# Kernel optimization log

Measured on AMD Instinct MI355X. Metric: run time of the kernel, lower is better.

Reference implementation:

```python
import math
import jax
import jax.numpy as jnp
from jax import lax
import numpy as np

D_MODEL = 1024
BATCH = 16
SEQ = 4096
DEPTH = 4

CHUNK = 64
BLOCK_Q = 128
N_BRANCH = 4
HEAD_DIM = 64
BRANCH_HEADS = 4
BRANCH_WIDTH = BRANCH_HEADS * HEAD_DIM

LRU_WIDTH = BRANCH_WIDTH
LRU_BLOCKS = BRANCH_HEADS
LRU_BLOCK = LRU_WIDTH // LRU_BLOCKS
LRU_C = 8.0
CONV_W = 4
SB_HEADS = BRANCH_HEADS
SB_WIDTH = BRANCH_WIDTH
GDN_HEADS = BRANCH_HEADS
GDN_WIDTH = BRANCH_WIDTH
RW_HEADS = BRANCH_HEADS
RW_WIDTH = BRANCH_WIDTH
W_LORA = 32
A_LORA = 32
G_LORA = 64
RW_LN_EPS = 64e-5
FFN_DIM = 2816
FFN_CONV_W = 3
EPS = 1e-6

LRU_IN = (LRU_WIDTH, LRU_WIDTH)
SB_IN = (SB_WIDTH, SB_WIDTH, SB_WIDTH)
GDN_IN = (GDN_WIDTH, GDN_WIDTH, GDN_WIDTH, GDN_WIDTH, GDN_HEADS, GDN_HEADS)
RW_IN = (RW_WIDTH, RW_WIDTH, RW_WIDTH, W_LORA, A_LORA, G_LORA)
MIXER_IN = (sum(LRU_IN), sum(SB_IN), sum(GDN_IN), sum(RW_IN))
IN_DIM = sum(MIXER_IN)


def _split(t, widths):
    cuts = [int(v) for v in np.cumsum(widths)[:-1]]
    return jnp.split(t, cuts, axis=-1)


def rms_norm(x, g):
    xf = x.astype(jnp.float32)
    y = xf * lax.rsqrt(jnp.mean(xf * xf, axis=-1, keepdims=True) + EPS)
    return (y * g.astype(jnp.float32)).astype(x.dtype)


def l2_normalize(t):
    return t * lax.rsqrt(jnp.sum(t * t, axis=-1, keepdims=True) + EPS)


def causal_depthwise_conv(x, w):
    width, seq = w.shape[0], x.shape[1]
    xp = jnp.pad(x, ((0, 0), (width - 1, 0), (0, 0)))
    return sum(xp[:, j:j + seq] * w[j] for j in range(width))


def token_shift(x):
    return jnp.pad(x, ((0, 0), (1, 0), (0, 0)))[:, :-1]


def rg_lru_branch(p, conv_w, conv_b, w_r, b_r, w_i, b_i, lam):
    bsz, seq, _ = p.shape
    x_in, y_in = _split(p, LRU_IN)
    u = (causal_depthwise_conv(x_in, conv_w) + conv_b).astype(jnp.float32)
    ub = u.reshape(bsz, seq, LRU_BLOCKS, LRU_BLOCK)
    r = jax.nn.sigmoid(jnp.einsum('bsne,nef->bsnf', ub, w_r.astype(jnp.float32)).reshape(bsz, seq, LRU_WIDTH) + b_r)
    i = jax.nn.sigmoid(jnp.einsum('bsne,nef->bsnf', ub, w_i.astype(jnp.float32)).reshape(bsz, seq, LRU_WIDTH) + b_i)
    log_a = -LRU_C * r * jax.nn.softplus(-lam.astype(jnp.float32))
    a = jnp.exp(log_a)
    b = jnp.sqrt(-jnp.expm1(2.0 * log_a)) * (i * u)

    def combine(e1, e2):
        return (e1[0] * e2[0], e2[0] * e1[1] + e2[1])

    _, h = lax.associative_scan(combine, (a, b), axis=1)
    return (h * jax.nn.gelu(y_in.astype(jnp.float32))).astype(p.dtype)


def stick_breaking_branch(p):
    bsz, seq, _ = p.shape
    q, k, v = [t.reshape(bsz, seq, SB_HEADS, HEAD_DIM).astype(jnp.float32) for t in _split(p, SB_IN)]
    scale = HEAD_DIM ** -0.5
    blocks = []
    for blk in range(seq // BLOCK_Q):
        start, end = blk * BLOCK_Q, (blk + 1) * BLOCK_Q
        z = jnp.einsum('bqhd,bshd->bhqs', q[:, start:end], k[:, :end]) * scale
        t_pos = start + jnp.arange(BLOCK_Q)
        s_pos = jnp.arange(end)
        past = s_pos[None, :] < t_pos[:, None]
        neg_log_keep = jnp.where(past, jax.nn.softplus(z), 0.0)
        between = lax.cumsum(neg_log_keep, axis=3, reverse=True) - neg_log_keep
        weight = jnp.where(past, jnp.exp(jax.nn.log_sigmoid(z) - between), 0.0)
        blocks.append(jnp.einsum('bhqs,bshd->bqhd', weight, v[:, :end]))
    return jnp.concatenate(blocks, axis=1).reshape(bsz, seq, SB_WIDTH).astype(p.dtype)


def chunked_gated_delta_rule(q, k, v, g, beta):
    bsz, seq, nh, dk = q.shape
    dv = v.shape[-1]
    nc = seq // CHUNK

    def chunks(t):
        return t.reshape(bsz, nc, CHUNK, nh, t.shape[-1]).transpose(0, 3, 1, 2, 4)

    q, k, v = chunks(q), chunks(k), chunks(v)
    g = g.reshape(bsz, nc, CHUNK, nh).transpose(0, 3, 1, 2)
    beta = beta.reshape(bsz, nc, CHUNK, nh).transpose(0, 3, 1, 2)
    G = jnp.cumsum(g, axis=-1)
    pos = jnp.arange(CHUNK)
    incl = pos[:, None] >= pos[None, :]
    strict = pos[:, None] > pos[None, :]
    decay = jnp.exp(jnp.where(incl, G[..., :, None] - G[..., None, :], -jnp.inf))
    k_beta = k * beta[..., None]
    lower = jnp.where(strict, jnp.einsum('bhnid,bhnjd->bhnij', k_beta, k) * decay, 0.0)
    rhs = jnp.concatenate([v * beta[..., None], k_beta * jnp.exp(G)[..., None]], axis=-1)
    sol = lax.linalg.triangular_solve(lower + jnp.eye(CHUNK, dtype=lower.dtype), rhs,
                                      left_side=True, lower=True, unit_diagonal=True)
    u_intra, w_state = sol[..., :dv], sol[..., dv:]
    qk = jnp.einsum('bhnid,bhnjd->bhnij', q, k) * decay
    q_dec = q * jnp.exp(G)[..., None]
    G_last = G[..., -1:]
    k_dec = k * jnp.exp(G_last - G)[..., None]
    chunk_decay = jnp.exp(G_last[..., 0])

    def step(state, inp):
        u_i, w_i, qk_i, qd_i, kd_i, cd_i = inp
        u = u_i - jnp.einsum('bhik,bhkv->bhiv', w_i, state)
        o = jnp.einsum('bhik,bhkv->bhiv', qd_i, state) + jnp.einsum('bhij,bhjv->bhiv', qk_i, u)
        state = state * cd_i[..., None, None] + jnp.einsum('bhjk,bhjv->bhkv', kd_i, u)
        return state, o

    xs = tuple(jnp.moveaxis(t, 2, 0) for t in (u_intra, w_state, qk, q_dec, k_dec, chunk_decay))
    _, o = lax.scan(step, jnp.zeros((bsz, nh, dk, dv), q.dtype), xs)
    return o.transpose(1, 0, 3, 2, 4).reshape(bsz, seq, nh, dv)


def gated_deltanet_branch(p, conv_w, a_log, dt_bias, norm_g):
    bsz, seq, _ = p.shape
    q, k, v, z, a_in, b_in = _split(p, GDN_IN)
    qkv = jax.nn.silu(causal_depthwise_conv(jnp.concatenate([q, k, v], axis=-1), conv_w)).astype(jnp.float32)

    def heads(t):
        return t.reshape(bsz, seq, GDN_HEADS, HEAD_DIM)

    q, k, v = [heads(t) for t in jnp.split(qkv, 3, axis=-1)]
    q = l2_normalize(q) * (HEAD_DIM ** -0.5)
    k = l2_normalize(k)
    beta = jax.nn.sigmoid(b_in.astype(jnp.float32))
    g = -jnp.exp(a_log.astype(jnp.float32)) * jax.nn.softplus(a_in.astype(jnp.float32) + dt_bias.astype(jnp.float32))
    o = chunked_gated_delta_rule(q, k, v, g, beta)
    o = o * lax.rsqrt(jnp.mean(o * o, axis=-1, keepdims=True) + EPS) * norm_g.astype(jnp.float32)
    o = o * jax.nn.silu(heads(z.astype(jnp.float32)))
    return o.reshape(bsz, seq, GDN_WIDTH).astype(p.dtype)


def rwkv7_scan(r, w, k, v, kk, a):
    bsz, _, nh, hd = r.shape

    def step(state, inp):
        r_t, w_t, k_t, v_t, kk_t, a_t = inp
        sa = jnp.einsum('bhvk,bhk->bhv', state, -kk_t)
        state = (state * w_t[:, :, None, :] + sa[..., None] * (kk_t * a_t)[:, :, None, :]
                 + v_t[..., None] * k_t[:, :, None, :])
        return state, jnp.einsum('bhvk,bhk->bhv', state, r_t)

    xs = tuple(jnp.moveaxis(t, 1, 0) for t in (r, w, k, v, kk, a))
    _, y = lax.scan(step, jnp.zeros((bsz, nh, hd, hd), r.dtype), xs)
    return jnp.moveaxis(y, 0, 1)


def rwkv7_branch(p, mu, w0, w_up, a0, a_up, g_up, k_k, k_a, r_k, ln_g, ln_b):
    bsz, seq, _ = p.shape
    pf = p.astype(jnp.float32)
    pf = pf + (token_shift(pf) - pf) * mu
    r, k, v, xw, xa, xg = _split(pf, RW_IN)
    w_log = -jax.nn.softplus(-(w0 + jnp.tanh(xw) @ w_up)) - 0.5
    decay = jnp.exp(-jnp.exp(w_log))
    a = jax.nn.sigmoid(a0 + xa @ a_up)
    gate = jax.nn.sigmoid(xg) @ g_up

    def heads(t):
        return t.reshape(bsz, seq, RW_HEADS, HEAD_DIM)

    kk = l2_normalize(heads(k * k_k))
    k = k * (1.0 + (a - 1.0) * k_a)
    r_h, k_h, v_h = heads(r), heads(k), heads(v)
    y = rwkv7_scan(r_h, heads(decay), k_h, v_h, kk, heads(a))
    mean = jnp.mean(y, axis=-1, keepdims=True)
    var = jnp.mean(jnp.square(y - mean), axis=-1, keepdims=True)
    y = ((y - mean) * lax.rsqrt(var + RW_LN_EPS)).reshape(bsz, seq, RW_WIDTH) * ln_g + ln_b
    bonus = jnp.sum(r_h * k_h * r_k, axis=-1, keepdims=True) * v_h
    return ((y + bonus.reshape(bsz, seq, RW_WIDTH)) * gate).astype(p.dtype)


def conv_ffn(h, w_gate, w_up, conv_w, w_down):
    a = causal_depthwise_conv(h @ w_gate, conv_w)
    return (jax.nn.gelu(a) * (h @ w_up)) @ w_down


def setup_inputs(seed: int = 0) -> dict:
    key = jax.random.key(seed)
    keys = iter(jax.random.split(key, 64))
    f32 = jnp.float32
    L, D = DEPTH, D_MODEL

    def nrm(shape, scale):
        return jax.random.normal(next(keys), shape, f32) * scale

    def uni(shape, lo, hi):
        return jax.random.uniform(next(keys), shape, f32, lo, hi)

    x = nrm((BATCH, SEQ, D), 1.0)
    c = nrm((BATCH, D), 1.0)
    s = uni((L, LRU_WIDTH), 0.9, 0.999) ** (1.0 / LRU_C)
    lru_lambda = jnp.log(s) - jnp.log1p(-s)
    dt = jnp.exp(uni((L, GDN_HEADS), math.log(1e-3), math.log(1e-1)))
    gdn_dt_bias = dt + jnp.log(-jnp.expm1(-dt))
    return {
        'x': x,
        'c': c,
        'norm1_g': 1.0 + nrm((L, D), 0.02),
        'norm2_g': 1.0 + nrm((L, D), 0.02),
        'final_g': 1.0 + nrm((D,), 0.02),
        'w_ada': nrm((L, D, 6 * D), D ** -0.5),
        'b_ada': nrm((L, 6 * D), 0.02),
        'w_in': nrm((L, D, IN_DIM), D ** -0.5),
        'lru_conv_w': nrm((L, CONV_W, LRU_WIDTH), CONV_W ** -0.5),
        'lru_conv_b': nrm((L, LRU_WIDTH), 0.02),
        'lru_w_r': nrm((L, LRU_BLOCKS, LRU_BLOCK, LRU_BLOCK), LRU_BLOCK ** -0.5),
        'lru_b_r': nrm((L, LRU_WIDTH), 0.02),
        'lru_w_i': nrm((L, LRU_BLOCKS, LRU_BLOCK, LRU_BLOCK), LRU_BLOCK ** -0.5),
        'lru_b_i': nrm((L, LRU_WIDTH), 0.02),
        'lru_lambda': lru_lambda,
        'gdn_conv_w': nrm((L, CONV_W, 3 * GDN_WIDTH), CONV_W ** -0.5),
        'gdn_a_log': jnp.log(uni((L, GDN_HEADS), 1.0, 16.0)),
        'gdn_dt_bias': gdn_dt_bias,
        'gdn_norm_g': 1.0 + nrm((L, HEAD_DIM), 0.02),
        'rw_mu': uni((L, sum(RW_IN)), 0.0, 1.0),
        'rw_w0': uni((L, RW_WIDTH), -6.0, -1.0),
        'rw_w_up': nrm((L, W_LORA, RW_WIDTH), W_LORA ** -0.5),
        'rw_a0': nrm((L, RW_WIDTH), 0.1),
        'rw_a_up': nrm((L, A_LORA, RW_WIDTH), A_LORA ** -0.5),
        'rw_g_up': nrm((L, G_LORA, RW_WIDTH), G_LORA ** -0.5),
        'rw_k_k': 0.85 + nrm((L, RW_WIDTH), 0.05),
        'rw_k_a': 1.0 + nrm((L, RW_WIDTH), 0.05),
        'rw_r_k': nrm((L, RW_HEADS, HEAD_DIM), 0.1),
# ... rest of the reference not shown
```

## Files before the change

### kernel.hip

```cpp
#include <hip/hip_runtime.h>
#include <hip/hip_cooperative_groups.h>
#include <cstdio>
namespace cg = cooperative_groups;

typedef unsigned short bf16_t;
typedef short bf16x8 __attribute__((ext_vector_type(8)));
typedef short s16x4 __attribute__((ext_vector_type(4)));
typedef float f32x4 __attribute__((ext_vector_type(4)));
typedef float f32x16 __attribute__((ext_vector_type(16)));
typedef unsigned u32x4 __attribute__((ext_vector_type(4)));
#define DI __device__ __forceinline__

constexpr int NTOK = 65536, DM = 1024, SEQ = 4096, PSTR = 3328, FFN = 2816, AUS = 5632;
constexpr int C_LRU_X = 0, C_LRU_Y = 256, C_SB_Q = 512, C_SB_K = 768, C_SB_V = 1024;
constexpr int C_GDN_Q = 1280, C_GDN_Z = 2048, C_GDN_A = 2304, C_GDN_B = 2308, C_RW = 2312;
constexpr float EPSF = 1e-6f;
#ifndef MASK
#define MASK 0x1ffff
#endif
#ifndef REP_M1
#define REP_M1 1
#endif
#ifndef REP_M2
#define REP_M2 1
// ... 34 lines not shown
       I_GCW, I_GAL, I_GDT, I_GNG, I_RMU, I_RW0, I_RWUP, I_RA0, I_RAUP, I_RGUP, I_RKK, I_RKA, I_RRK, I_RLG, I_RLB,
       I_WBR, I_WGATE, I_BGATE, I_WOUT, I_FWG, I_FWU, I_FCW, I_FWD };

DI float bf2f(bf16_t v) { return __uint_as_float(((unsigned)v) << 16); }
DI unsigned pack2(float lo, float hi) { unsigned r; asm("v_cvt_pk_bf16_f32 %0, %1, %2" : "=v"(r) : "v"(lo), "v"(hi)); return r; }
DI bf16_t f2bf(float x) { return (bf16_t)(pack2(x, x) & 0xffffu); }
DI float sigmoidf_(float x) { return 1.f / (1.f + __expf(-x)); }
DI float softplusf_(float x) { return fmaxf(x, 0.f) + __logf(1.f + __expf(-fabsf(x))); }
DI float siluf_(float x) { return x / (1.f + __expf(-x)); }
DI float geluf_(float x) { float u = 0.7978845608f * (x + 0.044715f * x * x * x); return x / (1.f + __expf(-2.f * u)); }
DI float tanhf_(float x) { return 1.f - 2.f / (1.f + __expf(2.f * x)); }
DI float wave_sum(float x) {
#pragma unroll
  for (int o = 32; o >= 1; o >>= 1) x += __shfl_xor(x, o);
  return x;
}
template <int CTRL> DI float dppf(float x) { return __int_as_float(__builtin_amdgcn_update_dpp(0, __float_as_int(x), CTRL, 0xf, 0xf, true)); }
DI float reduce8(float x) { x += dppf<0xB1>(x); x += dppf<0x4E>(x); x += dppf<0x141>(x); return x; }
DI f32x16 mfma32(bf16x8 a, bf16x8 b, f32x16 c) { return __builtin_amdgcn_mfma_f32_32x32x16_bf16(a, b, c, 0, 0, 0); }
DI f32x4 mfma16(bf16x8 a, bf16x8 b, f32x4 c) { return __builtin_amdgcn_mfma_f32_16x16x32_bf16(a, b, c, 0, 0, 0); }
DI int crow(int i, int h) { return (i & 3) + 8 * (i >> 2) + 4 * h; }

DI float modv(const float* modp, const float* bada, int l, int b, int idx) {
  const float* q = modp + ((size_t)(l * 16 + b)) * 6144 + idx;
  const size_t ks = (size_t)4 * 16 * 6144;
  return bada[l * 6144 + idx] + q[0] + q[ks] + q[2 * ks] + q[3 * ks];
}

DI int otid() { int t = threadIdx.x; asm volatile("" : "+v"(t)); return t; }
DI int obid() { int b = blockIdx.x; asm volatile("" : "+s"(b)); return b; }
DI void phase_mod(const Params& p, char* smem) {
  float* sm = (float*)smem;
  float* modp = (float*)(p.ws + OFF_MODP);
  const int tid = otid();
  if (obid() == 0 && tid < 64) ((unsigned*)(p.ws + OFF_CTR))[tid] = 0u;
  for (int item = obid(); item < 192; item += gridDim.x) {
    const int l = item / 48, rem = item % 48, jb = rem >> 2, kq = rem & 3;
    for (int i = 0; i < 8; ++i) {
      int e = tid + 512 * i; int b = e >> 8, k = e & 255;
      float cv = p.in[I_C][b * 1024 + kq * 256 + k];
      sm[e] = siluf_(cv);
    }
    __syncthreads();
    float acc[16];
#pragma unroll
    for (int b = 0; b < 16; ++b) acc[b] = 0.f;
    const float* wp = p.in[I_WADA] + ((size_t)l * 1024 + kq * 256) * 6144 + jb * 512 + tid;
    for (int k = 0; k < 256; k += 4) {
      float w0 = wp[(size_t)k * 6144], w1 = wp[(size_t)(k + 1) * 6144], w2 = wp[(size_t)(k + 2) * 6144], w3 = wp[(size_t)(k + 3) * 6144];
#pragma unroll
      for (int b = 0; b < 16; ++b) {
        f32x4 cv = *(const f32x4*)(sm + b * 256 + k);
        acc[b] += cv[0] * w0 + cv[1] * w1 + cv[2] * w2 + cv[3] * w3;
      }
    }
#pragma unroll
    for (int b = 0; b < 16; ++b) modp[((size_t)((kq * 4 + l) * 16 + b)) * 6144 + jb * 512 + tid] = acc[b];
    __syncthreads();
  }
}

DI void conv_tile(const float* src, bf16_t* dst, int K, int N, int k0, int n0, char* smem) {
  float* tile = (float*)smem;
  const int tid = otid();
#pragma unroll
  for (int it = 0; it < 2; ++it) {
    int kr = (tid >> 4) + 32 * it, nc = (tid & 15) * 4;
    f32x4 v = {0.f, 0.f, 0.f, 0.f};
    if (n0 + nc < N) v = *(const f32x4*)(src + (size_t)(k0 + kr) * N + n0 + nc);
    tile[kr * 65 + nc] = v[0]; tile[kr * 65 + nc + 1] = v[1]; tile[kr * 65 + nc + 2] = v[2]; tile[kr * 65 + nc + 3] = v[3];
  }
  __syncthreads();
  {
    int n = tid >> 3, kc = (tid & 7) * 8;
    unsigned o[4];
#pragma unroll
    for (int e = 0; e < 4; ++e) o[e] = pack2(tile[(kc + 2 * e) * 65 + n], tile[(kc + 2 * e + 1) * 65 + n]);
    uint4 ov = {o[0], o[1], o[2], o[3]};
    *(uint4*)(dst + (size_t)(n0 + n) * K + k0 + kc) = ov;
  }
  __syncthreads();
}

DI void phase_convert(const Params& p, int l, char* smem) {
  for (int t = obid(); t < 4480; t += gridDim.x) {
    const float* src; bf16_t* dst; int K, N, Npad, tt = t;
    if (tt < 832) { src = p.in[I_WIN] + (size_t)l * 1024 * 3208; dst = (bf16_t*)(p.ws + OFF_WIN); K = 1024; N = 3208; Npad = 3328; }
    else if ((tt -= 832) < 1024) { int br = tt >> 8; tt &= 255; src = p.in[I_WGATE] + ((size_t)l * 4 + br) * 1048576; dst = (bf16_t*)(p.ws + OFF_WG) + (size_t)br * 1048576; K = 1024; N = 1024; Npad = 1024; }
    else if ((tt -= 1024) < 256) { int br = tt >> 6; tt &= 63; src = p.in[I_WBR] + ((size_t)l * 4 + br) * 262144; dst = (bf16_t*)(p.ws + OFF_WBR) + (size_t)br * 262144; K = 256; N = 1024; Npad = 1024; }
    else if ((tt -= 256) < 256) { src = p.in[I_WOUT] + (size_t)l * 1048576; dst = (bf16_t*)(p.ws + OFF_WO); K = 1024; N = 1024; Npad = 1024; }
    else if ((tt -= 256) < 704) { src = p.in[I_FWG] + (size_t)l * 1024 * 2816; dst = (bf16_t*)(p.ws + OFF_WF); K = 1024; N = 2816; Npad = 2816; }
    else if ((tt -= 704) < 704) { src = p.in[I_FWU] + (size_t)l * 1024 * 2816; dst = (bf16_t*)(p.ws + OFF_WF) + (size_t)2816 * 1024; K = 1024; N = 2816; Npad = 2816; }
    else { tt -= 704; src = p.in[I_FWD] + (size_t)l * 2816 * 1024; dst = (bf16_t*)(p.ws + OFF_WD); K = 2816; N = 1024; Npad = 1024; }
    const int nNt = Npad >> 6;
    const int kt = tt / nNt, nt = tt % nNt;
    conv_tile(src, dst, K, N, kt * 64, nt * 64, smem);
  }
}

DI void phase_norm(const Params& p, const float* xin, const float* g, int l, int scale_idx, int shift_idx, bf16_t* hout, float* fout) {
  const float* modp = (const float*)(p.ws + OFF_MODP);
  const int lane = otid() & 63, wv = otid() >> 6;
  const int nw = gridDim.x * 8;
  const int rows_per = 32;
  for (int chunk = obid() * 8 + wv; chunk < NTOK / 32; chunk += nw) {
  const int row0 = chunk * rows_per;
  const int b = row0 / SEQ;
  f32x4 gv[4], sc[4], sh[4];
#pragma unroll
  for (int j = 0; j < 4; ++j) {
    int c = lane * 4 + 256 * j;
    gv[j] = *(const f32x4*)(g + c);
    if (hout) {
#pragma unroll
      for (int e = 0; e < 4; ++e) {
        sc[j][e] = 1.f + modv(modp, p.in[I_BADA], l, b, scale_idx + c + e);
        sh[j][e] = modv(modp, p.in[I_BADA], l, b, shift_idx + c + e);
      }
    }
  }
  for (int rr = 0; rr < rows_per; ++rr) {
    const size_t row = (size_t)row0 + rr;
    f32x4 xv[4]; float ss = 0.f;
#pragma unroll
    for (int j = 0; j < 4; ++j) {
      xv[j] = *(const f32x4*)(xin + row * DM + lane * 4 + 256 * j);
      ss += xv[j][0] * xv[j][0] + xv[j][1] * xv[j][1] + xv[j][2] * xv[j][2] + xv[j][3] * xv[j][3];
    }
    ss = wave_sum(ss);
    const float rs = rsqrtf(ss * (1.f / 1024.f) + EPSF);
#pragma unroll
    for (int j = 0; j < 4; ++j) {
      f32x4 y = xv[j] * rs * gv[j];
      if (hout) {
        y = y * sc[j] + sh[j];
        uint2 o = {pack2(y[0], y[1]), pack2(y[2], y[3])};
        *(uint2*)(hout + row * DM + lane * 4 + 256 * j) = o;
      } else {
        *(f32x4*)(fout + row * DM + lane * 4 + 256 * j) = y;
      }
    }
  }
  }
}

#define PG_LAS __attribute__((address_space(3)))
namespace pg {
constexpr int BM = 256, BK = 64, HALF = 128, HTB = HALF * BK * 2, NXCD = 8, WGM = 8;
DI int lds_byte(int r, int c) { const int st = (r >> 4) * 2 + (c >> 5), rr = r & 15, cc = c & 31, ob = rr * 64 + cc * 2; return st * 1024 + (ob ^ (((ob >> 9) & 1) << 5)); }
DI void stage_rc(int b, int& R, int& C) { const int st = b / 1024, sb = b % 1024, swz = sb ^ (((sb >> 9) & 1) << 5); R = (st >> 1) * 16 + swz / 64; C = (st & 1) * 32 + (swz % 64) / 2; }
DI int perm32(int rho) { const int n = rho >> 4, i = rho & 15; return 8 * (i >> 2) + 4 * n + (i & 3); }
struct Unit { int pm, pn; int aux; long ao, bo; };
template <int REP> struct Order {
  int nM, nN, nwg, G, c; long astep, bstep;
  DI void init(int M, int N, int G_, int c_, long astep_ = 0, long bstep_ = 0) { nM = M / BM; nN = N / BM; nwg = nM * nN; G = G_; c = c_; astep = astep_; bstep = bstep_; }
  DI bool next(int i, Unit& u) const {
    const int ti = i / REP, aux = i % REP;
    const long L = (long)ti * G + c; if (L >= nwg) return false;
    int wgid = (int)L; { const int q = nwg / NXCD, r = nwg % NXCD, xcd = wgid % NXCD, off = wgid / NXCD; wgid = (xcd < r ? xcd * (q + 1) : r * (q + 1) + (xcd - r) * q) + off; }
    const int nig = WGM * nN, gid = wgid / nig, fm = gid * WGM, gsz = (nM - fm) < WGM ? (nM - fm) : WGM;
    u.pm = fm + ((wgid % nig) % gsz); u.pn = (wgid % nig) / gsz; u.aux = aux; u.ao = aux * astep; u.bo = aux * bstep; return true;
  }
};
DI unsigned cvt_pk_bf16(float lo, float hi) { unsigned r; asm volatile("v_cvt_pk_bf16_f32 %0, %1, %2" : "=v"(r) : "v"(lo), "v"(hi)); return r; }

template <class Epi, class Sched>
DI void gemm_phase(PG_LAS unsigned char* lds, const bf16_t* Ag, int lda, const bf16_t* Bg, int K, const Sched& S, const Epi& E) {
  const int tid = otid(), wid = __builtin_amdgcn_readfirstlane(tid >> 6), lane = tid & 63, wr = wid >> 2, wc = wid & 3, fr = lane & 15, fq = lane >> 4;
  const int nt = K / BK;
  unsigned voffA[2], voffB[2];
#pragma unroll
  for (int i = 0; i < 2; ++i) { int R, C; stage_rc(tid * 16 + i * 8192, R, C); const int Rb = Epi::PERM ? ((R & ~31) + perm32(R & 31)) : R;
    voffA[i] = (unsigned)(R * lda + C) * 2u; voffB[i] = (unsigned)(Rb * K + C) * 2u; }
  const size_t kstep = (size_t)(BK * 2);
  const size_t hstepA = (size_t)HALF * lda * 2, hstepB = (size_t)HALF * K * 2;
  const size_t tstepA = 2 * hstepA, tstepB = 2 * hstepB;
  const unsigned ldsw = (unsigned)wid * 1024u;
  const int aoff = lds_byte(wr * 64 + fr, fq * 8), boff = lds_byte(wc * 32 + fr, fq * 8);
#define PG_SA(b, h) (((b) * 2 + (h)) * HTB)
#define PG_SB(b, h) ((4 + (b) * 2 + (h)) * HTB)
#define PG_STAGE(bufoff, gbase, voff) do { _Pragma("unroll") for (int _i = 0; _i < 2; ++_i) \
    __builtin_amdgcn_global_load_lds((const unsigned*)((const char*)(gbase) + (voff)[_i]), (PG_LAS unsigned*)(lds + (bufoff) + ldsw + _i * 8192), 16, 0, 0); } while (0)
#define PG_LDA(dst, b, h) do { _Pragma("unroll") for (int m = 0; m < 4; ++m) _Pragma("unroll") for (int k = 0; k < 2; ++k) dst[m][k] = *(const PG_LAS bf16x8*)(lds + PG_SA(b, h) + aoff + m * 2048 + k * 1024); } while (0)
#define PG_LDB(dst, b, h) do { _Pragma("unroll") for (int n = 0; n < 2; ++n) _Pragma("unroll") for (int k = 0; k < 2; ++k) dst[n][k] = *(const PG_LAS bf16x8*)(lds + PG_SB(b, h) + boff + n * 2048 + k * 1024); } while (0)
#define PG_MMA(ai, bj, At, Bt) do { __builtin_amdgcn_s_setprio(1); _Pragma("unroll") for (int m = 0; m < 4; ++m) _Pragma("unroll") for (int n = 0; n < 2; ++n) _Pragma("unroll") for (int k = 0; k < 2; ++k) \
    acc[ai][bj][m][n] = __builtin_amdgcn_mfma_f32_16x16x32_bf16(Bt[n][k], At[m][k], acc[ai][bj][m][n], 0, 0, 0); __builtin_amdgcn_s_setprio(0); } while (0)
#define PG_WAIT_V(n) asm volatile("s_waitcnt vmcnt(" #n ")" ::: "memory")
#define PG_WAIT_L(n) asm volatile("s_waitcnt lgkmcnt(" #n ")" ::: "memory")
#define PG_BAR __builtin_amdgcn_s_barrier()
#define PG_SCHED __builtin_amdgcn_sched_barrier(0)
  Unit cur, nxt; int ui = 0;
  if (!S.next(0, cur)) return;
  f32x4 acc[2][2][4][2];
#pragma unroll
  for (int a = 0; a < 2; ++a)
#pragma unroll
    for (int b = 0; b < 2; ++b)
#pragma unroll
      for (int m = 0; m < 4; ++m)
#pragma unroll
        for (int n = 0; n < 2; ++n) acc[a][b][m][n] = (f32x4){0.f, 0.f, 0.f, 0.f};
  bf16x8 At[4][2], B0[2][2], B1[2][2];
  const char* cA = (const char*)Ag + (size_t)cur.pm * tstepA + cur.ao; const char* cB = (const char*)Bg + (size_t)cur.pn * tstepB + cur.bo;
  PG_STAGE(PG_SB(0, 0), cB, voffB); PG_STAGE(PG_SA(0, 0), cA, voffA); PG_STAGE(PG_SB(0, 1), cB + hstepB, voffB); PG_STAGE(PG_SA(0, 1), cA + hstepA, voffA);
  if (wr == 1) PG_BAR;
  PG_WAIT_V(4); PG_BAR;
  PG_STAGE(PG_SB(1, 0), cB + kstep, voffB); PG_STAGE(PG_SA(1, 0), cA + kstep, voffA); PG_STAGE(PG_SB(1, 1), cB + hstepB + kstep, voffB);
  PG_WAIT_V(6); PG_BAR;
  for (;;) {
    const bool has_next = S.next(ui + 1, nxt);
    const char* nA = has_next ? (const char*)Ag + (size_t)nxt.pm * tstepA + nxt.ao : cA; const char* nB = has_next ? (const char*)Bg + (size_t)nxt.pn * tstepB + nxt.bo : cB;
#pragma unroll 1
    for (int t = 0; t < nt; t += 2) {
      const bool last = (t == nt - 2);
      const char* a1 = cA + (size_t)(t + 1) * kstep;
      const char* a2 = last ? nA : cA + (size_t)(t + 2) * kstep; const char* b2 = last ? nB : cB + (size_t)(t + 2) * kstep;
      const char* a3 = a2 + kstep; const char* b3 = b2 + kstep;
      PG_LDB(B0, 0, 0); PG_SCHED; PG_LDA(At, 0, 0); PG_STAGE(PG_SA(1, 1), a1 + hstepA, voffA);
      PG_WAIT_L(8); PG_BAR; PG_WAIT_L(0); PG_MMA(0, 0, At, B0); PG_BAR; PG_SCHED;
      PG_LDB(B1, 0, 1); PG_STAGE(PG_SB(0, 0), b2, voffB);
      PG_BAR; PG_WAIT_L(0); PG_MMA(0, 1, At, B1); PG_BAR;
      PG_LDA(At, 0, 1); PG_STAGE(PG_SA(0, 0), a2, voffA);
      PG_BAR; PG_WAIT_L(0); PG_MMA(1, 0, At, B0); PG_BAR; PG_SCHED;
      PG_STAGE(PG_SB(0, 1), b2 + hstepB, voffB);
      PG_WAIT_V(6); PG_BAR; PG_MMA(1, 1, At, B1); PG_BAR;
      PG_LDB(B0, 1, 0); PG_SCHED; PG_LDA(At, 1, 0); PG_STAGE(PG_SA(0, 1), a2 + hstepA, voffA);
      PG_WAIT_L(8); PG_BAR; PG_WAIT_L(0); PG_MMA(0, 0, At, B0); PG_BAR; PG_SCHED;
      PG_LDB(B1, 1, 1); PG_STAGE(PG_SB(1, 0), b3, voffB);
      PG_BAR; PG_WAIT_L(0); PG_MMA(0, 1, At, B1); PG_BAR;
      PG_LDA(At, 1, 1); PG_STAGE(PG_SA(1, 0), a3, voffA);
      PG_BAR; PG_WAIT_L(0); PG_MMA(1, 0, At, B0); PG_BAR; PG_SCHED;
      PG_STAGE(PG_SB(1, 1), b3 + hstepB, voffB);
      PG_WAIT_V(6); PG_BAR; PG_MMA(1, 1, At, B1); PG_BAR;
    }
    E(acc, cur, wr, wc, fr, fq);
    if (!has_next) break;
#pragma unroll
    for (int a = 0; a < 2; ++a)
#pragma unroll
      for (int b = 0; b < 2; ++b)
#pragma unroll
        for (int m = 0; m < 4; ++m)
#pragma unroll
          for (int n = 0; n < 2; ++n) acc[a][b][m][n] = (f32x4){0.f, 0.f, 0.f, 0.f};
    cur = nxt; cA = nA; cB = nB; ++ui;
  }
  PG_WAIT_V(0);
  if (wr == 0) PG_BAR;
  PG_BAR;
#undef PG_SA
#undef PG_SB
#undef PG_STAGE
#undef PG_LDA
#undef PG_LDB
#undef PG_MMA
#undef PG_WAIT_V
#undef PG_WAIT_L
#undef PG_BAR
#undef PG_SCHED
}

template <int ACT> struct EpiBf16 {
  static constexpr bool PERM = true;
  bf16_t* O; int ldc; const float* bias;
  DI void operator()(const f32x4 (&acc)[2][2][4][2], const Unit& u, int wr, int wc, int fr, int fq) const {
    const int row0 = u.pm * BM + wr * 64 + fr, col0 = u.pn * BM + wc * 32 + 8 * fq;
    f32x4 bv[2][2];
#pragma unroll
    for (int bj = 0; bj < 2; ++bj)
#pragma unroll
      for (int n = 0; n < 2; ++n) bv[bj][n] = ACT ? *(const f32x4*)(bias + col0 + bj * HALF + 4 * n) : (f32x4){0.f, 0.f, 0.f, 0.f};
#pragma unroll
    for (int ai = 0; ai < 2; ++ai)
#pragma unroll
      for (int m = 0; m < 4; ++m) { bf16_t* rowp = O + (size_t)(row0 + ai * HALF + m * 16) * ldc + col0;
#pragma unroll
        for (int bj = 0; bj < 2; ++bj) { f32x4 v0 = acc[ai][bj][m][0] + bv[bj][0], v1 = acc[ai][bj][m][1] + bv[bj][1];
          if (ACT) {
#pragma unroll
            for (int j = 0; j < 4; ++j) { v0[j] = sigmoidf_(v0[j]); v1[j] = sigmoidf_(v1[j]); } }
          u32x4 w; w.x = cvt_pk_bf16(v0[0], v0[1]); w.y = cvt_pk_bf16(v0[2], v0[3]); w.z = cvt_pk_bf16(v1[0], v1[1]); w.w = cvt_pk_bf16(v1[2], v1[3]);
          *(u32x4*)(rowp + bj * HALF) = w; } }
  }
};
struct EpiBranch {
  static constexpr bool PERM = true;
  bf16_t* MIX; const bf16_t* G;
  DI void operator()(const f32x4 (&acc)[2][2][4][2], const Unit& u, int wr, int wc, int fr, int fq) const {
    const int row0 = u.pm * BM + wr * 64 + fr, col0 = u.pn * BM + wc * 32 + 8 * fq;
#pragma unroll
    for (int ai = 0; ai < 2; ++ai)
#pragma unroll
      for (int m = 0; m < 4; ++m) {
        asm volatile("" ::: "memory");
        const size_t row = (size_t)(row0 + ai * HALF + m * 16);
        bf16_t* mp = MIX + row * DM + col0; const bf16_t* gp = G + row * 4096 + u.aux * 1024 + col0;
#pragma unroll
        for (int bj = 0; bj < 2; ++bj) {
          const bf16x8 gv = *(const bf16x8*)(gp + bj * HALF);
          float o[8];
#pragma unroll
          for (int j = 0; j < 4; ++j) { o[j] = bf2f((bf16_t)gv[j]) * acc[ai][bj][m][0][j]; o[4 + j] = bf2f((bf16_t)gv[4 + j]) * acc[ai][bj][m][1][j]; }
          if (u.aux > 0) {
            const bf16x8 mv = *(const bf16x8*)(mp + bj * HALF);
#pragma unroll
            for (int j = 0; j < 8; ++j) o[j] += bf2f((bf16_t)mv[j]);
          }
          u32x4 w; w.x = cvt_pk_bf16(o[0], o[1]); w.y = cvt_pk_bf16(o[2], o[3]); w.z = cvt_pk_bf16(o[4], o[5]); w.w = cvt_pk_bf16(o[6], o[7]);
          *(u32x4*)(mp + bj * HALF) = w;
        }
      }
  }
};
struct EpiResid {
  static constexpr bool PERM = false;
  const float* xold; float* xnew; const float* modp; const float* bada; int l, gate_idx;
  DI void operator()(const f32x4 (&acc)[2][2][4][2], const Unit& u, int wr, int wc, int fr, int fq) const {
    const int row0 = u.pm * BM + wr * 64 + fr, col0 = u.pn * BM + wc * 32 + 4 * fq;
    const int b = (u.pm * BM) / SEQ;
    f32x4 gv[2][2];
#pragma unroll
    for (int bj = 0; bj < 2; ++bj)
#pragma unroll
      for (int n = 0; n < 2; ++n)
#pragma unroll
        for (int j = 0; j < 4; ++j) gv[bj][n][j] = modv(modp, bada, l, b, gate_idx + col0 + bj * HALF + n * 16 + j);
#pragma unroll
    for (int ai = 0; ai < 2; ++ai)
#pragma unroll
      for (int m = 0; m < 4; ++m) { const size_t ro = (size_t)(row0 + ai * HALF + m * 16) * DM + col0;
#pragma unroll
        for (int bj = 0; bj < 2; ++bj)
#pragma unroll
          for (int n = 0; n < 2; ++n) {
            const f32x4 xo = *(const f32x4*)(xold + ro + bj * HALF + n * 16);
            *(f32x4*)(xnew + ro + bj * HALF + n * 16) = xo + gv[bj][n] * acc[ai][bj][m][n];
          } }
  }
};
struct EpiFfnAct {
  static constexpr bool PERM = true;
  bf16_t* ACT; const bf16_t* APRE; const float* cw;
  DI void operator()(const f32x4 (&acc)[2][2][4][2], const Unit& u, int wr, int wc, int fr, int fq) const {
    const int row0 = u.pm * BM + wr * 64 + fr, col0 = u.pn * BM + wc * 32 + 8 * fq;
#pragma unroll
    for (int ai = 0; ai < 2; ++ai)
#pragma unroll
      for (int m = 0; m < 4; ++m) {
        asm volatile("" ::: "memory");
        const int row = row0 + ai * HALF + m * 16; const int sp = row & (SEQ - 1);
        const bf16_t* ap = APRE + (size_t)row * FFN + col0;
        bf16_t* op = ACT + (size_t)row * FFN + col0;
#pragma unroll
        for (int bj = 0; bj < 2; ++bj) {
          const int c = bj * HALF;
          const bf16x8 z8 = {0, 0, 0, 0, 0, 0, 0, 0};
          const bf16x8 a0 = *(const bf16x8*)(ap + c);
          const bf16x8 a1 = sp >= 1 ? *(const bf16x8*)(ap - FFN + c) : z8;
          const bf16x8 a2 = sp >= 2 ? *(const bf16x8*)(ap - 2 * FFN + c) : z8;
          float o[8];
#pragma unroll
          for (int hh = 0; hh < 2; ++hh) {
            const f32x4 w0 = *(const f32x4*)(cw + col0 + c + 4 * hh), w1 = *(const f32x4*)(cw + FFN + col0 + c + 4 * hh), w2 = *(const f32x4*)(cw + 2 * FFN + col0 + c + 4 * hh);
#pragma unroll
            for (int j = 0; j < 4; ++j) {
              const float cv = w0[j] * bf2f((bf16_t)a2[4 * hh + j]) + w1[j] * bf2f((bf16_t)a1[4 * hh + j]) + w2[j] * bf2f((bf16_t)a0[4 * hh + j]);
              o[4 * hh + j] = geluf_(cv) * acc[ai][bj][m][hh][j];
            }
          }
          u32x4 w; w.x = cvt_pk_bf16(o[0], o[1]); w.y = cvt_pk_bf16(o[2], o[3]); w.z = cvt_pk_bf16(o[4], o[5]); w.w = cvt_pk_bf16(o[6], o[7]);
          *(u32x4*)(op + c) = w;
        }
      }
  }
};
}

DI void phase_ffn_act(const Params& p, int l) {
  bf16_t* AU = (bf16_t*)(p.ws + OFF_P);
  const float* cw = p.in[I_FCW] + (size_t)l * 3 * FFN;
  const int nthr = gridDim.x * NTHR;
  for (int run = obid() * NTHR + otid(); run < 1024 * 352; run += nthr) {
    const int ch = run / 352, j8 = run % 352, j0 = j8 * 8;
    float w0[8], w1[8], w2[8];
#pragma unroll
    for (int e = 0; e < 8; ++e) { w0[e] = cw[j0 + e]; w1[e] = cw[FFN + j0 + e]; w2[e] = cw[2 * FFN + j0 + e]; }
    const int t0 = ch * 64, s0 = t0 % SEQ;
    float a1[8], a2[8];
#pragma unroll
    for (int e = 0; e < 8; ++e) { a1[e] = 0.f; a2[e] = 0.f; }
    if (s0 > 0) {
      bf16x8 v1 = *(const bf16x8*)(AU + (size_t)(t0 - 1) * AUS + j0);
      bf16x8 v2 = *(const bf16x8*)(AU + (size_t)(t0 - 2) * AUS + j0);
#pragma unroll
      for (int e = 0; e < 8; ++e) { a1[e] = bf2f((bf16_t)v1[e]); a2[e] = bf2f((bf16_t)v2[e]); }
    }
    for (int t = t0; t < t0 + 64; ++t) {
      bf16x8 va = *(const bf16x8*)(AU + (size_t)t * AUS + j0);
      bf16x8 vu = *(const bf16x8*)(AU + (size_t)t * AUS + FFN + j0);
      float o[8];
#pragma unroll
      for (int e = 0; e < 8; ++e) {
        float a0 = bf2f((bf16_t)va[e]);
        float cv = w0[e] * a2[e] + w1[e] * a1[e] + w2[e] * a0;
        o[e] = geluf_(cv) * bf2f((bf16_t)vu[e]);
        a2[e] = a1[e]; a1[e] = a0;
      }
      uint4 ov = {pack2(o[0], o[1]), pack2(o[2], o[3]), pack2(o[4], o[5]), pack2(o[6], o[7])};
      *(uint4*)(AU + (size_t)t * AUS + FFN + j0) = ov;
    }
  }
}

DI float mixf(bf16_t cur, bf16_t prev, float mu) { const float c = bf2f(cur); return c + (bf2f(prev) - c) * mu; }
DI void rw_prep_item(const Params& p, int l, int item, char* smem) {
  const bf16_t* P = (const bf16_t*)(p.ws + OFF_P);
  bf16_t* RD = (bf16_t*)(p.ws + OFF_L);
  bf16_t* RKK = (bf16_t*)(p.ws + OFF_L + GSZ);
  bf16_t* RA = (bf16_t*)(p.ws + OFF_L + 2 * GSZ);
  bf16_t* RG = (bf16_t*)(p.ws + OFF_L + 3 * GSZ);
  float* BON = (float*)(p.ws + OFF_BON);
  const int b = item >> 6, ct = item & 63;
  const int tid = otid(), lane = tid & 63, wv = tid >> 6, hd = wv & 3, tp = wv >> 2;
  float* st = (float*)smem + wv * 128;
  const int hc = hd * 64 + lane;
  const float* mu = p.in[I_RMU] + (size_t)l * 896;
  float wup[32], aup[32], gup[64];
  {
    const float* wp = p.in[I_RWUP] + (size_t)l * 32 * 256 + hc;
    const float* ap = p.in[I_RAUP] + (size_t)l * 32 * 256 + hc;
    const float* gp = p.in[I_RGUP] + (size_t)l * 64 * 256 + hc;
    asm volatile("" : "+v"(wp), "+v"(ap), "+v"(gp));
#pragma unroll
    for (int j = 0; j < 32; ++j) { wup[j] = wp[j * 256]; aup[j] = ap[j * 256]; }
#pragma unroll
    for (int j = 0; j < 64; ++j) gup[j] = gp[j * 256];
  }
  const float w0c = p.in[I_RW0][l * 256 + hc], a0c = p.in[I_RA0][l * 256 + hc], kkc = p.in[I_RKK][l * 256 + hc],
              kac = p.in[I_RKA][l * 256 + hc], rkc = p.in[I_RRK][l * 256 + hc];
  const float mu_r = mu[hc], mu_k = mu[256 + hc], mu_1 = mu[768 + lane], mu_2 = mu[832 + lane];
  const size_t tok0 = (size_t)b * SEQ + ct * 64 + tp;
  bf16_t nx[8];
#define RWLOAD(i_)                                                                         \
  {                                                                                        \
    const bf16_t* pr_ = P + (tok0 + 2 * (i_)) * PSTR + C_RW;                               \
    nx[0] = pr_[hc]; nx[1] = pr_[256 + hc]; nx[2] = pr_[768 + lane]; nx[3] = pr_[832 + lane]; \
    if (ct * 64 + tp + 2 * (i_) > 0) {                                                     \
      const bf16_t* pp_ = pr_ - PSTR;                                                      \
      nx[4] = pp_[hc]; nx[5] = pp_[256 + hc]; nx[6] = pp_[768 + lane]; nx[7] = pp_[832 + lane]; \
    } else { nx[4] = 0; nx[5] = 0; nx[6] = 0; nx[7] = 0; }                                 \
  }
  RWLOAD(0);
#pragma unroll 1
  for (int i = 0; i < 32; ++i) {
    bf16_t cu[8];
#pragma unroll
    for (int e = 0; e < 8; ++e) cu[e] = nx[e];
    if (i + 1 < 32) RWLOAD(i + 1);
    const float r = mixf(cu[0], cu[4], mu_r), k = mixf(cu[1], cu[5], mu_k), m1 = mixf(cu[2], cu[6], mu_1), m2 = mixf(cu[3], cu[7], mu_2);
    __builtin_amdgcn_wave_barrier();
    st[lane] = lane < 32 ? tanhf_(m1) : m1;
    st[64 + lane] = sigmoidf_(m2);
    __builtin_amdgcn_wave_barrier();
    float wl = w0c, al = a0c, gt = 0.f;
#pragma unroll
    for (int j4 = 0; j4 < 8; ++j4) {
      const f32x4 tx = *(const f32x4*)(st + 4 * j4), xa = *(const f32x4*)(st + 32 + 4 * j4);
#pragma unroll
      for (int e = 0; e < 4; ++e) { wl += tx[e] * wup[4 * j4 + e]; al += xa[e] * aup[4 * j4 + e]; }
    }
#pragma unroll
    for (int j4 = 0; j4 < 16; ++j4) {
      const f32x4 sg = *(const f32x4*)(st + 64 + 4 * j4);
#pragma unroll
      for (int e = 0; e < 4; ++e) gt += sg[e] * gup[4 * j4 + e];
    }
    const float wlog = -softplusf_(-wl) - 0.5f;
    const float ee = __expf(wlog);
    const float dd = 1.f - __expf(-ee);
    const float a = sigmoidf_(al);
    const float kkr = k * kkc;
    const float kp = k * (1.f + (a - 1.f) * kac);
    const float ss = wave_sum(kkr * kkr);
    const float kk = kkr * rsqrtf(ss + EPSF);
    const float bn = wave_sum(r * kp * rkc);
    const size_t tok = tok0 + 2 * i;
    RD[tok * 256 + hc] = f2bf(dd); RKK[tok * 256 + hc] = f2bf(kk); RA[tok * 256 + hc] = f2bf(a); RG[tok * 256 + hc] = f2bf(gt);
    if (lane == 0) BON[tok * 4 + hd] = bn;
  }
#undef RWLOAD
}

DI void rwkv_scan_item(const Params& p, int l, int b, int hd, int half, char* smem) {
  const bf16_t* P = (const bf16_t*)(p.ws + OFF_P);
  bf16_t* O = (bf16_t*)(p.ws + OFF_O);
  const bf16_t* RD = (const bf16_t*)(p.ws + OFF_L);
  const bf16_t* RKK = (const bf16_t*)(p.ws + OFF_L + GSZ);
  const bf16_t* RA = (const bf16_t*)(p.ws + OFF_L + 2 * GSZ);
  float* fb = (float*)smem;
  float* Yb = fb + 2 * 6208;
  const int tid = otid(), lane = tid & 63, wv = tid >> 6;
  const int hc = hd * 64 + lane;
  constexpr int NCH = SEQ / 16;
  float S[8];
#pragma unroll
  for (int j = 0; j < 8; ++j) S[j] = 0.f;
  const int rl = lane >> 3, kq = lane & 7, vloc = (wv & 3) * 8 + rl, vrow = half * 32 + vloc;
  const float* mu = p.in[I_RMU] + (size_t)l * 896;
  const float mu_r = mu[hc], mu_k = mu[256 + hc], mu_v = mu[512 + hc];
  const float kac = p.in[I_RKA][l * 256 + hc];
  const int pw = wv & 3;
  unsigned raw[4][9];
#pragma unroll
  for (int j = 0; j < 4; ++j)
#pragma unroll
    for (int e = 0; e < 9; ++e) raw[j][e] = 0u;
#define RAWLOAD(i_)                                                                                 \
  {                                                                                                 \
    _Pragma("unroll") for (int j = 0; j < 4; ++j) {                                                 \
      const int s_ = (i_) * 16 + pw * 4 + j;                                                        \
      const size_t tok_ = (size_t)b * SEQ + s_;                                                     \
      const bf16_t* pr_ = P + tok_ * PSTR + C_RW;                                                   \
      raw[j][0] = pr_[hc]; raw[j][1] = pr_[256 + hc]; raw[j][2] = pr_[512 + hc];                    \
      if (s_ > 0) { raw[j][3] = (pr_ - PSTR)[hc]; raw[j][4] = (pr_ - PSTR)[256 + hc]; raw[j][5] = (pr_ - PSTR)[512 + hc]; } \
      else { raw[j][3] = 0u; raw[j][4] = 0u; raw[j][5] = 0u; }                                      \
      raw[j][6] = RD[tok_ * 256 + hc]; raw[j][7] = RKK[tok_ * 256 + hc]; raw[j][8] = RA[tok_ * 256 + hc]; \
    }                                                                                               \
  }
// ... 532 lines not shown
#pragma unroll
      for (int e = 0; e < 64; ++e) { wr[e] = wrp[e * 64]; wi[e] = wip[e * 64]; }
    }
    const float br = p.in[I_LBR][l * 256 + c], bi = p.in[I_LBI][l * 256 + c];
    const float lamsp = softplusf_(-p.in[I_LLAM][l * 256 + c]);
    float hl = carry, ac = 1.f;
    for (int t = sc * 32; t < sc * 32 + 32; ++t) {
      float ar = br, ai = bi;
#pragma unroll
      for (int e4 = 0; e4 < 16; ++e4) {
        const f32x4 uu = *(const f32x4*)(U + t * 256 + n * 64 + e4 * 4);
#pragma unroll
        for (int e = 0; e < 4; ++e) { ar += uu[e] * wr[e4 * 4 + e]; ai += uu[e] * wi[e4 * 4 + e]; }
      }
      const float rg = sigmoidf_(ar), ig = sigmoidf_(ai);
      const float la = -8.f * rg * lamsp;
      const float a = __expf(la);
      const float bb = sqrtf(fmaxf(0.f, 1.f - __expf(2.f * la))) * (ig * U[t * 256 + c]);
      hl = a * hl + bb; ac *= a;
      if (mode == 1) {
        const size_t tok = (size_t)b * SEQ + ct * 64 + t;
        const float y = bf2f(P[tok * PSTR + C_LRU_Y + c]);
        O[tok * DM + c] = f2bf(hl * geluf_(y));
      }
    }
    if (mode == 0) {
      const int ck = ct * 2 + sc;
      CA[((size_t)b * 128 + ck) * 256 + c] = ac; CH[((size_t)b * 128 + ck) * 256 + c] = hl;
    }
  }
}


#define XB_TMO      128
#define XB_XCNT(j)  (256  + 64 * (j))
#define XB_XSUB(j)  (1280 + 64 * (j))
#define XB_XGEN(j)  (2304 + 64 * (j))
#define XB_TOP      3328
#define XB_TOPGEN   3392
#define XCD_BAR_WORDS 3456
#define XB_SPIN_CAP (1u << 18)
#define XLAS __attribute__((address_space(3)))
DI unsigned xb_ld(unsigned* p)              { return __hip_atomic_load(p, __ATOMIC_RELAXED, __HIP_MEMORY_SCOPE_AGENT); }
DI unsigned xb_add(unsigned* p, unsigned v) { return __hip_atomic_fetch_add(p, v, __ATOMIC_RELAXED, __HIP_MEMORY_SCOPE_AGENT); }
DI unsigned xb_xcc_id() { return (unsigned)__builtin_amdgcn_s_getreg((3 << 11) | 20) & 0xFu; }
#define XB_SPIN(cond, bar) do { unsigned _sp = 0; while (cond) { __builtin_amdgcn_s_sleep(1); \
    if ((++_sp & 255u) == 0u) { if (xb_ld(&(bar)[XB_TMO])) break; if (_sp > XB_SPIN_CAP) { atomicAdd(&(bar)[XB_TMO], 1u); break; } } } } while (0)
struct XcdBarrier { unsigned* bar; unsigned x; volatile XLAS unsigned* st; };
DI XcdBarrier xcd_barrier_post(unsigned* bar, volatile XLAS unsigned* st) {
  XcdBarrier b; b.bar = bar; b.x = xb_xcc_id(); b.st = st;
  if (threadIdx.x == 0) (void)xb_add(&bar[XB_XCNT(b.x)], 1u);
  return b;
}
DI void xcd_barrier_complete(unsigned* bar, unsigned x, unsigned& nloc, unsigned& nx) {
  const unsigned G = gridDim.x * gridDim.y * gridDim.z;
  unsigned sum, cnt, mine, sp = 0u;
  for (;;) {
    sum = 0u; cnt = 0u; mine = 0u;
#pragma unroll
    for (unsigned j = 0; j < 16; ++j) { const unsigned c = xb_ld(&bar[XB_XCNT(j)]); sum += c; cnt += (c > 0u) ? 1u : 0u; mine = (j == x) ? c : mine; }
    if (sum == G) break;
    __builtin_amdgcn_s_sleep(1);
    if ((++sp & 255u) == 0u) { if (xb_ld(&bar[XB_TMO])) break; if (sp > XB_SPIN_CAP) { atomicAdd(&bar[XB_TMO], 1u); break; } }
  }
  nloc = mine > 0u ? mine : 1u; nx = cnt > 0u ? cnt : 1u;
}
DI void xcd_barrier(const XcdBarrier& b) {
  asm volatile("s_waitcnt vmcnt(0)" ::: "memory");
  __syncthreads();
  if (threadIdx.x == 0) {
    unsigned* bar = b.bar;
    __builtin_amdgcn_s_waitcnt(0);
    unsigned nloc = b.st[0], nx = b.st[1];
    if (nloc == 0u) { xcd_barrier_complete(bar, b.x, nloc, nx); b.st[0] = nloc; b.st[1] = nx; }
    const unsigned old = xb_add(&bar[XB_XSUB(b.x)], 1u);
    const unsigned gen = old / nloc;
    if (old + 1u == (gen + 1u) * nloc) {
      __builtin_amdgcn_fence(__ATOMIC_RELEASE, "agent");
      asm volatile("s_waitcnt vmcnt(0)" ::: "memory");
      const unsigned og = xb_add(&bar[XB_TOP], 1u);
      const unsigned tg = og / nx;
      if (og + 1u == (tg + 1u) * nx) xb_add(&bar[XB_TOPGEN], 1u);
      else XB_SPIN(xb_ld(&bar[XB_TOPGEN]) == tg, bar);
      __builtin_amdgcn_fence(__ATOMIC_ACQUIRE, "agent");
      xb_add(&bar[XB_XGEN(b.x)], 1u);
      asm volatile("s_waitcnt vmcnt(0)" ::: "memory");
    } else {
      XB_SPIN(xb_ld(&bar[XB_XGEN(b.x)]) == gen, bar);
      __builtin_amdgcn_fence(__ATOMIC_ACQUIRE, "agent");
      asm volatile("s_waitcnt vmcnt(0)" ::: "memory");
    }
  }
  __syncthreads();
}

__global__ void __launch_bounds__(NTHR) mega(Params p) {
  extern __shared__ __attribute__((aligned(16))) char smem[];
  cg::grid_group grid = cg::this_grid();
  const int tid = threadIdx.x;
  bf16_t* H = (bf16_t*)(p.ws + OFF_H);
  bf16_t* PB = (bf16_t*)(p.ws + OFF_P);
  PG_LAS unsigned char* lds = (PG_LAS unsigned char*)smem;
  volatile XLAS unsigned* xst = (volatile XLAS unsigned*)(smem + 131072);
  if (tid < 2) xst[tid] = 0u;
  __syncthreads();
  const XcdBarrier xb = xcd_barrier_post((unsigned*)(p.ws + OFF_BAR), xst);

  for (int rep = 0; rep < REP_MISC; ++rep) {
  if (MASK & 1) phase_mod(p, smem);
  grid.sync();
  }
  for (int l = 0; l < 4; ++l) {
    const float* xcur = (l == 0) ? p.in[I_X] : p.out;
    for (int rep = 0; rep < REP_MISC; ++rep) {
    if (MASK & 2) phase_convert(p, l, smem);
    if (MASK & 4) phase_norm(p, xcur, p.in[I_N1G] + l * 1024, l, 1024, 0, H, nullptr);
    xcd_barrier(xb);
    }
    for (int rep = 0; rep < REP_G; ++rep) {
    if (MASK & 8) { pg::Order<1> S; S.init(NTOK, PSTR, gridDim.x, blockIdx.x); pg::EpiBf16<0> E{PB, PSTR, nullptr};
      pg::gemm_phase(lds, H, DM, (const bf16_t*)(p.ws + OFF_WIN), 1024, S, E); }
    xcd_barrier(xb);
    }
    for (int rep = 0; rep < REP_M1; ++rep) {
    for (int it = blockIdx.x; it < 5120; it += gridDim.x) {
      if (it < 2048) { if (MASK & 32) gdn_intra_item(p, l, it, smem); }
      else if (it < 3072) { if (MASK & 64) sb_item(p, it - 2048, smem); }
      else if (it < 4096) { if (MASK & 128) lru_item(p, l, it - 3072, smem, 0); }
      else { if (MASK & 16) rw_prep_item(p, l, it - 4096, smem); }
      __syncthreads();
    }
    xcd_barrier(xb);
    }
    for (int rep = 0; rep < REP_M2; ++rep) {
    if (blockIdx.x < 128) {
      if (MASK & 16) rwkv_scan_item(p, l, blockIdx.x >> 3, (blockIdx.x >> 1) & 3, blockIdx.x & 1, smem);
    } else {
      if (blockIdx.x < 192) { if (MASK & 256) gdn_rec_item(p, l, (blockIdx.x - 128) >> 2, (blockIdx.x - 128) & 3, smem); }
      unsigned* ctr = (unsigned*)(p.ws + OFF_CTR) + l * 4 + rep;
      volatile int* slot = (volatile int*)(smem + 110016);
      for (;;) {
        __syncthreads();
        if (tid == 0) *slot = (int)atomicAdd(ctr, 1u);
        __syncthreads();
        const int it = *slot;
        if (it >= 1024) break;
        if (MASK & 512) lru_item(p, l, it, smem, 1);
      }
    }
    xcd_barrier(xb);
    }
    for (int rep = 0; rep < REP_G; ++rep) {
    for (int half = 0; half < 2; ++half) {
      bf16_t* GH = (bf16_t*)(p.ws + OFF_P + 134217728);
      if (half == 0 && rep == 0) { if (MASK & 16) rwkv_post(p, l); __syncthreads(); }
      if (MASK & 1024) { pg::Order<1> S; S.init(NTOK / 2, 4096, gridDim.x, blockIdx.x); pg::EpiBf16<1> E{GH, 4096, p.in[I_BGATE] + (size_t)l * 4096};
        pg::gemm_phase(lds, H + (size_t)half * 32768 * DM, DM, (const bf16_t*)(p.ws + OFF_WG), 1024, S, E); }
      xcd_barrier(xb);
      if (MASK & 1024) { pg::Order<4> S; S.init(NTOK / 2, 1024, gridDim.x, blockIdx.x, 512, 524288); pg::EpiBranch E{PB + (size_t)half * 32768 * DM, GH};
        pg::gemm_phase(lds, (const bf16_t*)(p.ws + OFF_O) + (size_t)half * 32768 * DM, DM, (const bf16_t*)(p.ws + OFF_WBR), 256, S, E); }
      xcd_barrier(xb);
    }
    }
    if (MASK & 2048) { pg::Order<1> S; S.init(NTOK, 1024, gridDim.x, blockIdx.x); pg::EpiResid E{xcur, p.out, (const float*)(p.ws + OFF_MODP), p.in[I_BADA], l, 2048};
      pg::gemm_phase(lds, PB, DM, (const bf16_t*)(p.ws + OFF_WO), 1024, S, E); }
    xcd_barrier(xb);
    for (int rep = 0; rep < REP_MISC; ++rep) {
    if (MASK & 4096) phase_norm(p, p.out, p.in[I_N2G] + l * 1024, l, 4096, 3072, H, nullptr);
    xcd_barrier(xb);
    }
    for (int rep = 0; rep < REP_G; ++rep) {
    if (MASK & 8192) { pg::Order<1> S; S.init(NTOK, FFN, gridDim.x, blockIdx.x); pg::EpiBf16<0> E{PB, FFN, nullptr};
      pg::gemm_phase(lds, H, DM, (const bf16_t*)(p.ws + OFF_WF), 1024, S, E); }
    xcd_barrier(xb);
    if (MASK & 8192) { pg::Order<1> S; S.init(NTOK, FFN, gridDim.x, blockIdx.x); pg::EpiFfnAct E{PB + (size_t)NTOK * FFN, PB, p.in[I_FCW] + (size_t)l * 3 * FFN};
      pg::gemm_phase(lds, H, DM, (const bf16_t*)(p.ws + OFF_WF) + (size_t)FFN * 1024, 1024, S, E); }
    xcd_barrier(xb);
    }
    if (MASK & 32768) { pg::Order<1> S; S.init(NTOK, 1024, gridDim.x, blockIdx.x); pg::EpiResid E{p.out, p.out, (const float*)(p.ws + OFF_MODP), p.in[I_BADA], l, 5120};
      pg::gemm_phase(lds, PB + (size_t)NTOK * FFN, FFN, (const bf16_t*)(p.ws + OFF_WD), FFN, S, E); }
    xcd_barrier(xb);
  }
  if (MASK & 65536) phase_norm(p, p.out, p.in[I_FG], 0, 0, 0, nullptr, p.out);
}

extern "C" void kernel_launch(void* const* d_in, const int* in_sizes, int n_in,
                              void* d_out, int out_size, void* d_ws, size_t ws_size,
                              hipStream_t stream) {
  if (ws_size < WS_NEED || n_in < 38) { fprintf(stderr, "workspace too small: %zu < %zu\n", ws_size, (size_t)WS_NEED); return; }
  (void)hipFuncSetAttribute((const void*)mega, hipFuncAttributeMaxDynamicSharedMemorySize, SMEM_BYTES);
  int dev = 0, cus = 0, per_cu = 0;
  (void)hipGetDevice(&dev);
  (void)hipDeviceGetAttribute(&cus, hipDeviceAttributeMultiprocessorCount, dev);
  (void)hipOccupancyMaxActiveBlocksPerMultiprocessor(&per_cu, mega, NTHR, SMEM_BYTES);
  if (per_cu < 1 || cus < 1) { fprintf(stderr, "occupancy query failed (%d, %d)\n", per_cu, cus); return; }
  if (cus > 256) cus = 256;
  const int grid_blocks = cus;
  Params p{};
  for (int i = 0; i < 38; ++i) p.in[i] = (const float*)d_in[i];
  p.out = (float*)d_out; p.ws = (char*)d_ws;
  (void)hipMemsetAsync((char*)d_ws + OFF_BAR, 0, XCD_BAR_WORDS * 4, stream);
  void* args[] = {&p};
  hipError_t e = hipLaunchCooperativeKernel((void*)mega, dim3(grid_blocks), dim3(NTHR), args, SMEM_BYTES, stream);
  if (e != hipSuccess) fprintf(stderr, "cooperative launch failed: %s (grid %d)\n", hipGetErrorString(e), grid_blocks);
}
```

Baseline: 21.76 ms.

## Swap gate and branch GEMM order, fusing sigmoid gating into gate GEMM epilogue

The branch projections (o_b W_branch_b) are now computed first into a bf16 buffer with a per-column-block A offset, and the gate GEMM (h W_gate) runs second with K=1024 per branch. Its epilogue applies sigmoid plus bias, multiplies by the stored branch output and accumulates across the four branches in an fp32 scratch buffer, writing bf16 on the last branch. This reorders which GEMM owns the reduction across branches so the heavier K=1024 GEMM does the fusion. In exchange it adds fp32 read-modify-write traffic to the scratch buffer, and the rwkv_post sync becomes a grid-level barrier.

```diff
diff --git a/kernel.hip b/kernel.hip
--- a/kernel.hip
+++ b/kernel.hip
@@ -210,14 +210,15 @@
 DI int perm32(int rho) { const int n = rho >> 4, i = rho & 15; return 8 * (i >> 2) + 4 * n + (i & 3); }
 struct Unit { int pm, pn; int aux; long ao, bo; };
 template <int REP> struct Order {
-  int nM, nN, nwg, G, c; long astep, bstep;
-  DI void init(int M, int N, int G_, int c_, long astep_ = 0, long bstep_ = 0) { nM = M / BM; nN = N / BM; nwg = nM * nN; G = G_; c = c_; astep = astep_; bstep = bstep_; }
+  int nM, nN, nwg, G, c, ashift; long astep, bstep, apnstep;
+  DI void init(int M, int N, int G_, int c_, long astep_ = 0, long bstep_ = 0, int ashift_ = 0, long apnstep_ = 0) {
+    nM = M / BM; nN = N / BM; nwg = nM * nN; G = G_; c = c_; astep = astep_; bstep = bstep_; ashift = ashift_; apnstep = apnstep_; }
   DI bool next(int i, Unit& u) const {
     const int ti = i / REP, aux = i % REP;
     const long L = (long)ti * G + c; if (L >= nwg) return false;
     int wgid = (int)L; { const int q = nwg / NXCD, r = nwg % NXCD, xcd = wgid % NXCD, off = wgid / NXCD; wgid = (xcd < r ? xcd * (q + 1) : r * (q + 1) + (xcd - r) * q) + off; }
     const int nig = WGM * nN, gid = wgid / nig, fm = gid * WGM, gsz = (nM - fm) < WGM ? (nM - fm) : WGM;
-    u.pm = fm + ((wgid % nig) % gsz); u.pn = (wgid % nig) / gsz; u.aux = aux; u.ao = aux * astep; u.bo = aux * bstep; return true;
+    u.pm = fm + ((wgid % nig) % gsz); u.pn = (wgid % nig) / gsz; u.aux = aux; u.ao = aux * astep + (long)(u.pn >> ashift) * apnstep; u.bo = aux * bstep; return true;
   }
 };
 DI unsigned cvt_pk_bf16(float lo, float hi) { unsigned r; asm volatile("v_cvt_pk_bf16_f32 %0, %1, %2" : "=v"(r) : "v"(lo), "v"(hi)); return r; }
@@ -432,6 +433,50 @@
       }
   }
 };
+struct EpiGateMix {
+  static constexpr bool PERM = true;
+  bf16_t* MIX; float* MIX32; const bf16_t* BH; const float* bias;
+  DI void operator()(const f32x4 (&acc)[2][2][4][2], const Unit& u, int wr, int wc, int fr, int fq) const {
+    const int row0 = u.pm * BM + wr * 64 + fr, col0 = u.pn * BM + wc * 32 + 8 * fq;
+    const bool rmw = u.aux > 0, fin = u.aux == 3;
+    f32x4 bv[2][2];
+#pragma unroll
+    for (int bj = 0; bj < 2; ++bj)
+#pragma unroll
+      for (int n = 0; n < 2; ++n) bv[bj][n] = *(const f32x4*)(bias + u.aux * 1024 + col0 + bj * HALF + 4 * n);
+    const f32x4 z4 = {0.f, 0.f, 0.f, 0.f};
+    bf16x8 nb[2]; f32x4 nm[2][2];
+#define GM_LOAD(it_) { const size_t row_ = (size_t)(row0 + ((it_) >> 2) * HALF + ((it_) & 3) * 16); \
+      _Pragma("unroll") for (int bj = 0; bj < 2; ++bj) { nb[bj] = *(const bf16x8*)(BH + row_ * 4096 + u.aux * 1024 + col0 + bj * HALF); \
+        nm[bj][0] = rmw ? *(const f32x4*)(MIX32 + row_ * DM + col0 + bj * HALF) : z4; nm[bj][1] = rmw ? *(const f32x4*)(MIX32 + row_ * DM + col0 + bj * HALF + 4) : z4; } }
+    GM_LOAD(0);
+#pragma unroll
+    for (int it = 0; it < 8; ++it) {
+      const int ai = it >> 2, m = it & 3;
+      bf16x8 cb[2]; f32x4 cm[2][2];
+#pragma unroll
+      for (int bj = 0; bj < 2; ++bj) { cb[bj] = nb[bj]; cm[bj][0] = nm[bj][0]; cm[bj][1] = nm[bj][1]; }
+      if (it + 1 < 8) GM_LOAD(it + 1);
+      const size_t ro = (size_t)(row0 + ai * HALF + m * 16) * DM + col0;
+#pragma unroll
+      for (int bj = 0; bj < 2; ++bj) {
+        f32x4 o[2];
+#pragma unroll
+        for (int hh = 0; hh < 2; ++hh)
+#pragma unroll
+          for (int j = 0; j < 4; ++j)
+            o[hh][j] = sigmoidf_(acc[ai][bj][m][hh][j] + bv[bj][hh][j]) * bf2f((bf16_t)cb[bj][4 * hh + j]) + cm[bj][hh][j];
+        if (fin) {
+          u32x4 w; w.x = cvt_pk_bf16(o[0][0], o[0][1]); w.y = cvt_pk_bf16(o[0][2], o[0][3]); w.z = cvt_pk_bf16(o[1][0], o[1][1]); w.w = cvt_pk_bf16(o[1][2], o[1][3]);
+          *(u32x4*)(MIX + ro + bj * HALF) = w;
+        } else {
+          *(f32x4*)(MIX32 + ro + bj * HALF) = o[0]; *(f32x4*)(MIX32 + ro + bj * HALF + 4) = o[1];
+        }
+      }
+    }
+#undef GM_LOAD
+  }
+};
 }
 
 DI void phase_ffn_act(const Params& p, int l) {
@@ -1270,13 +1315,13 @@
     }
     for (int rep = 0; rep < REP_G; ++rep) {
     for (int half = 0; half < 2; ++half) {
-      bf16_t* GH = (bf16_t*)(p.ws + OFF_P + 134217728);
-      if (half == 0 && rep == 0) { if (MASK & 16) rwkv_post(p, l); __syncthreads(); }
-      if (MASK & 1024) { pg::Order<1> S; S.init(NTOK / 2, 4096, gridDim.x, blockIdx.x); pg::EpiBf16<1> E{GH, 4096, p.in[I_BGATE] + (size_t)l * 4096};
+      bf16_t* BH = (bf16_t*)(p.ws + OFF_P + 134217728);
+      if (half == 0 && rep == 0) { if (MASK & 16) rwkv_post(p, l); xcd_barrier(xb); }
+      if (MASK & 1024) { pg::Order<1> S; S.init(NTOK / 2, 4096, gridDim.x, blockIdx.x, 0, 0, 2, 512); pg::EpiBf16<0> E{BH, 4096, nullptr};
+        pg::gemm_phase(lds, (const bf16_t*)(p.ws + OFF_O) + (size_t)half * 32768 * DM, DM, (const bf16_t*)(p.ws + OFF_WBR), 256, S, E); }
+      xcd_barrier(xb);
+      if (MASK & 1024) { pg::Order<4> S; S.init(NTOK / 2, 1024, gridDim.x, blockIdx.x, 0, 2097152); pg::EpiGateMix E{PB + (size_t)half * 32768 * DM, (float*)(p.ws + OFF_G), BH, p.in[I_BGATE] + (size_t)l * 4096};
         pg::gemm_phase(lds, H + (size_t)half * 32768 * DM, DM, (const bf16_t*)(p.ws + OFF_WG), 1024, S, E); }
-      xcd_barrier(xb);
-      if (MASK & 1024) { pg::Order<4> S; S.init(NTOK / 2, 1024, gridDim.x, blockIdx.x, 512, 524288); pg::EpiBranch E{PB + (size_t)half * 32768 * DM, GH};
-        pg::gemm_phase(lds, (const bf16_t*)(p.ws + OFF_O) + (size_t)half * 32768 * DM, DM, (const bf16_t*)(p.ws + OFF_WBR), 256, S, E); }
       xcd_barrier(xb);
     }
     }
```

Measured after the change: 21.43 ms. Within noise of the previous version (-1.5%).
